# Kernel optimization log

Measured on AMD Instinct MI355X. Metric: run time of the kernel, lower is better.

Reference implementation:

```python
"""Hybrid autoregressive decoder trunk: DEPTH post-norm (DeepNorm) layers.
Each layer:
  x <- LayerNorm(ALPHA * x + M(x)),   x <- LayerNorm(ALPHA * x + SwiGLU(x))
where the token-mixing sublayer M runs three parallel branches on the same input x
(the previous post-LN output), all fed by ONE combined input projection:
  A: chunked causal gMLP spatial gating (chunks of 128 positions, 8 channel groups)
  B: mLSTM matrix memory (4 heads, exponential input gate, sigmoid forget gate,
     running-max stabiliser), evaluated chunkwise-parallel with a scan over chunks
  C: 4-head cross-attention into MEM_LEN fixed memory tokens
Each branch is projected to D_MODEL, scaled by its own per-channel sigmoid gate
(computed from x), summed, and passed through one output projection.
Inputs : x (BATCH, SEQ, D_MODEL), mem (BATCH, MEM_LEN, D_MODEL), per-layer
         parameters stacked along a leading DEPTH axis.
Output : (BATCH, SEQ, D_MODEL).
"""
import jax, jax.numpy as jnp
from jax import lax
import numpy as np

D_MODEL = 2048
BATCH = 4
SEQ = 4096
DEPTH = 4

MEM_LEN = 256
G_CHUNK = 128
G_GROUPS = 8
G_GROUP_DIM = D_MODEL // 16
G_WIDTH = G_GROUPS * G_GROUP_DIM
M_HEADS = 4
M_QK_DIM = D_MODEL // 8
M_V_DIM = D_MODEL // 4
M_QK_WIDTH = M_HEADS * M_QK_DIM
M_V_WIDTH = M_HEADS * M_V_DIM
M_CHUNK = 64
M_CONV = 4
X_HEADS = 4
X_HEAD_DIM = D_MODEL // 8
X_WIDTH = X_HEADS * X_HEAD_DIM
N_BRANCH = 3
D_FF = ((-(-8 * D_MODEL // 3) + 255) // 256) * 256
ALPHA = (2 * DEPTH) ** 0.25
BETA = (8 * DEPTH) ** -0.25
IN_SPLITS = (G_WIDTH, G_WIDTH, 2 * M_QK_WIDTH, M_V_WIDTH, M_V_WIDTH,
             M_HEADS, M_HEADS, X_WIDTH, N_BRANCH * D_MODEL)
IN_WIDTH = sum(IN_SPLITS)
IN_OFFSETS = tuple(int(o) for o in np.cumsum(IN_SPLITS)[:-1])
F_GATE_OFFSET = sum(IN_SPLITS[:6])
LN_EPS = 1e-5


def layer_norm(x, g, b):
    xf = x.astype(jnp.float32)
    mu = jnp.mean(xf, -1, keepdims=True)
    var = jnp.mean(jnp.square(xf - mu), -1, keepdims=True)
    return ((xf - mu) * lax.rsqrt(var + LN_EPS) * g + b).astype(x.dtype)


def head_norm(h):
    hf = h.astype(jnp.float32)
    mu = jnp.mean(hf, -1, keepdims=True)
    var = jnp.mean(jnp.square(hf - mu), -1, keepdims=True)
    return (hf - mu) * lax.rsqrt(var + LN_EPS)


def causal_depthwise_conv(x, w, b):
    k = w.shape[0]
    y = lax.conv_general_dilated(x, w[:, None, :], window_strides=(1,),
                                 padding=[(k - 1, 0)],
                                 dimension_numbers=('NWC', 'WIO', 'NWC'),
                                 feature_group_count=x.shape[-1])
    return y + b


def chunked_spatial_gating(u, v, ln_g, ln_b, w_s, b_s):
    B, S, _ = v.shape
    v = layer_norm(v, ln_g, ln_b)
    vc = v.reshape(B, S // G_CHUNK, G_CHUNK, G_GROUPS, G_GROUP_DIM)
    causal = jnp.tril(jnp.ones((G_CHUNK, G_CHUNK), dtype=bool))
    w = jnp.where(causal, w_s, 0)
    mixed = jnp.einsum('gts,bcsgd->bctgd', w, vc) + b_s.T[None, None, :, :, None]
    return u * mixed.reshape(B, S, G_WIDTH)


def mlstm_chunkwise(q, k, v, i_pre, f_pre):
    B, S, H, dk = q.shape
    dv = v.shape[-1]
    L = M_CHUNK
    NC = S // L
    f32 = jnp.float32

    def to_chunks(t):
        t = t.astype(f32).reshape((B, NC, L, H) + t.shape[3:])
        return jnp.moveaxis(t, (1, 3), (0, 2))

    qc = to_chunks(q)
    kc = to_chunks(k) * (dk ** -0.5)
    vc = to_chunks(v)
    ic = to_chunks(i_pre)
    lfc = to_chunks(jax.nn.log_sigmoid(f_pre.astype(f32)))
    causal = jnp.tril(jnp.ones((L, L), dtype=bool))

    def step(carry, xs):
        C, n, m = carry
        qb, kb, vb, ib, lfb = xs
        b = jnp.cumsum(lfb, axis=-1)
        D = jnp.where(causal, b[..., :, None] - b[..., None, :] + ib[..., None, :], -jnp.inf)
        m_inter = b + m[..., None]
        m_row = jnp.maximum(jnp.max(D, -1), m_inter)
        P = jnp.exp(D - m_row[..., None]) * jnp.einsum('bhtk,bhsk->bhts', qb, kb)
        w_inter = jnp.exp(m_inter - m_row)
        num = (jnp.einsum('bhts,bhsv->bhtv', P, vb)
               + w_inter[..., None] * jnp.einsum('bhtk,bhkv->bhtv', qb, C))
        den = jnp.sum(P, -1) + w_inter * jnp.einsum('bhtk,bhk->bht', qb, n)
        h = num / jnp.maximum(jnp.abs(den), jnp.exp(-m_row))[..., None]
        b_last = b[..., -1]
        g = b_last[..., None] - b + ib
        m_new = jnp.maximum(b_last + m, jnp.max(g, -1))
        w_state = jnp.exp(g - m_new[..., None])
        decay = jnp.exp(b_last + m - m_new)
        C = decay[..., None, None] * C + jnp.einsum('bhs,bhsk,bhsv->bhkv', w_state, kb, vb)
        n = decay[..., None] * n + jnp.einsum('bhs,bhsk->bhk', w_state, kb)
        return (C, n, m_new), h

    init = (jnp.zeros((B, H, dk, dv), f32), jnp.zeros((B, H, dk), f32), jnp.zeros((B, H), f32))
    _, h = lax.scan(step, init, (qc, kc, vc, ic, lfc))
    return jnp.moveaxis(h, (0, 2), (1, 3)).reshape(B, S, H, dv)


def memory_cross_attention(q, k, v):
    s = jnp.einsum('bshd,bmhd->bhsm', q, k).astype(jnp.float32) * (q.shape[-1] ** -0.5)
    p = jax.nn.softmax(s, axis=-1).astype(v.dtype)
    return jnp.einsum('bhsm,bmhd->bshd', p, v)


def token_mixer(x, mem_n, w_in, b_in, g_ln_g, g_ln_b, g_ws, g_bs, m_conv_w, m_conv_b,
                m_norm_g, x_w_kv, w_pa, w_pb, w_pc, w_out):
    B, S, _ = x.shape
    z = x @ w_in + b_in
    zu, zv, zqk, zvm, zo, zi, zf, zqx, zg = jnp.split(z, IN_OFFSETS, axis=-1)
    y_a = chunked_spatial_gating(jax.nn.gelu(zu), jax.nn.gelu(zv), g_ln_g, g_ln_b, g_ws, g_bs)
    qk = jax.nn.silu(causal_depthwise_conv(zqk, m_conv_w, m_conv_b))
    q_m, k_m = jnp.split(qk, 2, axis=-1)
    h = mlstm_chunkwise(q_m.reshape(B, S, M_HEADS, M_QK_DIM), k_m.reshape(B, S, M_HEADS, M_QK_DIM),
                        zvm.reshape(B, S, M_HEADS, M_V_DIM), zi, zf)
    h = head_norm(h).reshape(B, S, M_V_WIDTH) * m_norm_g
    y_b = (jax.nn.sigmoid(zo) * h).astype(x.dtype)
    k_x, v_x = jnp.split(mem_n @ x_w_kv, 2, axis=-1)
    y_c = memory_cross_attention(zqx.reshape(B, S, X_HEADS, X_HEAD_DIM),
                                 k_x.reshape(B, -1, X_HEADS, X_HEAD_DIM),
                                 v_x.reshape(B, -1, X_HEADS, X_HEAD_DIM)).reshape(B, S, X_WIDTH)
    gates = jax.nn.sigmoid(zg).reshape(B, S, N_BRANCH, D_MODEL)
    merged = (gates[:, :, 0] * (y_a @ w_pa) + gates[:, :, 1] * (y_b @ w_pb)
              + gates[:, :, 2] * (y_c @ w_pc))
    return merged @ w_out


def swiglu_ffn(x, w_gu, w_down):
    gate, up = jnp.split(x @ w_gu, 2, axis=-1)
    return (jax.nn.silu(gate) * up) @ w_down


def setup_inputs(seed: int = 0) -> dict:
    key = jax.random.key(seed)
    keys = iter(jax.random.split(key, 32))
    L = DEPTH

    def nrm(shape, scale):
        return scale * jax.random.normal(next(keys), shape, jnp.float32)

    x = nrm((BATCH, SEQ, D_MODEL), 1.0)
    mem = nrm((BATCH, MEM_LEN, D_MODEL), 1.0)
    mem_ln_g = 1.0 + nrm((D_MODEL,), 0.02)
    mem_ln_b = nrm((D_MODEL,), 0.02)
    w_in = nrm((L, D_MODEL, IN_WIDTH), D_MODEL ** -0.5)
    b_in = nrm((L, IN_WIDTH), 0.02)
    f_bias = jnp.linspace(3.0, 6.0, M_HEADS, dtype=jnp.float32)
    b_in = b_in.at[:, F_GATE_OFFSET:F_GATE_OFFSET + M_HEADS].add(f_bias)
    g_ln_g = 1.0 + nrm((L, G_WIDTH), 0.02)
    g_ln_b = nrm((L, G_WIDTH), 0.02)
    g_ws = nrm((L, G_GROUPS, G_CHUNK, G_CHUNK), G_CHUNK ** -0.5)
    g_bs = 1.0 + nrm((L, G_GROUPS, G_CHUNK), 0.02)
    m_conv_w = nrm((L, M_CONV, 2 * M_QK_WIDTH), M_CONV ** -0.5)
    m_conv_b = nrm((L, 2 * M_QK_WIDTH), 0.02)
    m_norm_g = 1.0 + nrm((L, M_V_WIDTH), 0.02)
    x_w_kv = nrm((L, D_MODEL, 2 * X_WIDTH), D_MODEL ** -0.5)
    w_pa = nrm((L, G_WIDTH, D_MODEL), G_WIDTH ** -0.5)
    w_pb = nrm((L, M_V_WIDTH, D_MODEL), M_V_WIDTH ** -0.5)
    w_pc = nrm((L, X_WIDTH, D_MODEL), X_WIDTH ** -0.5)
    w_out = nrm((L, D_MODEL, D_MODEL), BETA * D_MODEL ** -0.5)
    ln1_g = 1.0 + nrm((L, D_MODEL), 0.02)
    ln1_b = nrm((L, D_MODEL), 0.02)
    w_gu = nrm((L, D_MODEL, 2 * D_FF), D_MODEL ** -0.5)
    w_down = nrm((L, D_FF, D_MODEL), BETA * D_FF ** -0.5)
    ln2_g = 1.0 + nrm((L, D_MODEL), 0.02)
    ln2_b = nrm((L, D_MODEL), 0.02)
    return {'x': x, 'mem': mem, 'mem_ln_g': mem_ln_g, 'mem_ln_b': mem_ln_b,
            'w_in': w_in, 'b_in': b_in, 'g_ln_g': g_ln_g, 'g_ln_b': g_ln_b,
            'g_ws': g_ws, 'g_bs': g_bs, 'm_conv_w': m_conv_w, 'm_conv_b': m_conv_b,
            'm_norm_g': m_norm_g, 'x_w_kv': x_w_kv, 'w_pa': w_pa, 'w_pb': w_pb,
            'w_pc': w_pc, 'w_out': w_out, 'ln1_g': ln1_g, 'ln1_b': ln1_b,
            'w_gu': w_gu, 'w_down': w_down, 'ln2_g': ln2_g, 'ln2_b': ln2_b}


def reference(x, mem, mem_ln_g, mem_ln_b, w_in, b_in, g_ln_g, g_ln_b, g_ws, g_bs,
              m_conv_w, m_conv_b, m_norm_g, x_w_kv, w_pa, w_pb, w_pc, w_out,
              ln1_g, ln1_b, w_gu, w_down, ln2_g, ln2_b):
    mem_n = layer_norm(mem, mem_ln_g, mem_ln_b)
    for l in range(DEPTH):
        mix = token_mixer(x, mem_n, w_in[l], b_in[l], g_ln_g[l], g_ln_b[l], g_ws[l], g_bs[l],
                          m_conv_w[l], m_conv_b[l], m_norm_g[l], x_w_kv[l],
                          w_pa[l], w_pb[l], w_pc[l], w_out[l])
        x = layer_norm(ALPHA * x + mix, ln1_g[l], ln1_b[l])
        x = layer_norm(ALPHA * x + swiglu_ffn(x, w_gu[l], w_down[l]), ln2_g[l], ln2_b[l])
    return x
```

## Files before the change

### kernel.hip

```cpp
#include <hip/hip_runtime.h>
#include <cstdio>
#include <cstdint>

#ifndef MK_PER_PHASE
#define MK_PER_PHASE 0
#endif

#define LAS __attribute__((address_space(3)))
#define GAS __attribute__((address_space(1)))
typedef unsigned short bf16_t;
typedef short bf16x8 __attribute__((ext_vector_type(8)));
typedef float f32x4 __attribute__((ext_vector_type(4)));
typedef float f32x2 __attribute__((ext_vector_type(2)));
typedef unsigned u32x4 __attribute__((ext_vector_type(4)));
typedef unsigned u32x2 __attribute__((ext_vector_type(2)));

constexpr int T = 16384, D = 2048, SEQ = 4096, NBATCH = 4, DEPTH = 4, MEMLEN = 256;
constexpr int INW = 15368, ZW = 15360, FF = 5632;
constexpr int ZU = 0, ZV = 1024, ZQK = 2048, ZVM = 4096, ZO = 6144, ZQX = 8192, ZG = 9216;
constexpr int SRC_GATE = 8192;
constexpr float LN_EPS = 1e-5f;
constexpr float ALPHA = 1.681792830507429f;

constexpr size_t MiB = 1u << 20;
// ... 107 lines not shown
    }
    nloc = mine > 0u ? mine : 1u; nx = cnt > 0u ? cnt : 1u;
}
__device__ __forceinline__ void xcd_barrier(const XcdBarrier& b, const int tid_) {
    asm volatile("s_waitcnt vmcnt(0)" ::: "memory");
    __syncthreads();
    if (tid_ == 0) {
        unsigned* bar = b.bar;
        __builtin_amdgcn_s_waitcnt(0);
        unsigned nloc = b.st[0], nx = b.st[1];
        if (nloc == 0u) { xcd_barrier_complete(bar, b.x, nloc, nx); b.st[0] = nloc; b.st[1] = nx; }
        const unsigned old = xb_add(&bar[XB_XSUB(b.x)], 1u);
        const unsigned gen = old / nloc;
        if (old + 1u == (gen + 1u) * nloc) {
            __builtin_amdgcn_fence(__ATOMIC_RELEASE, "agent");
            asm volatile("s_waitcnt vmcnt(0)" ::: "memory");
            const unsigned og = xb_add(&bar[XB_TOP], 1u);
            const unsigned tg = og / nx;
            if (og + 1u == (tg + 1u) * nx) xb_add(&bar[XB_TOPGEN], 1u);
            else XB_SPIN(xb_ld(&bar[XB_TOPGEN]) == tg, bar);
            __builtin_amdgcn_fence(__ATOMIC_ACQUIRE, "agent");
            xb_add(&bar[XB_XGEN(b.x)], 1u);
            asm volatile("s_waitcnt vmcnt(0)" ::: "memory");
        } else {
            XB_SPIN(xb_ld(&bar[XB_XGEN(b.x)]) == gen, bar);
            __builtin_amdgcn_fence(__ATOMIC_ACQUIRE, "agent");
            asm volatile("s_waitcnt vmcnt(0)" ::: "memory");
        }
    }
    __syncthreads();
}

namespace pg8 {
constexpr int BM = 256, BK = 64, HALF = 128, HTB = HALF * BK * 2, STAGE_BYTES = 8 * HTB, NXCD = 8, WGM = 4;
__host__ __device__ __forceinline__ int lds_byte(int r, int c) { const int st = (r >> 4) * 2 + (c >> 5), rr = r & 15, cc = c & 31, ob = rr * 64 + cc * 2; return st * 1024 + (ob ^ (((ob >> 9) & 1) << 5)); }
__host__ __device__ __forceinline__ void stage_rc(int b, int& R, int& C) { const int st = b / 1024, sb = b % 1024, swz = sb ^ (((sb >> 9) & 1) << 5); R = (st >> 1) * 16 + swz / 64; C = (st & 1) * 32 + (swz % 64) / 2; }
__host__ __device__ __forceinline__ int perm32(int rho) { const int n = rho >> 4, i = rho & 15; return 8 * (i >> 2) + 4 * n + (i & 3); }
struct Unit { int pm, pn; };
template <int LDA_, int LDB_, int K_, long A_PM, long A_PN, long B_PB, long B_PN> struct GemmT { const bf16_t* A; const bf16_t* Bt;
    static constexpr int lda = LDA_, ldb = LDB_, K = K_;
    __device__ __forceinline__ const char* a_ptr(const Unit& u) const { return (const char*)(A + (size_t)((long)u.pm * A_PM + (long)u.pn * A_PN)); }
    __device__ __forceinline__ const char* b_ptr(const Unit& u) const { return (const char*)(Bt + (size_t)((long)(u.pm >> 4) * B_PB + (long)u.pn * B_PN)); } };
template <int LDA_, int LDB_, int K_> using GemmStd = GemmT<LDA_, LDB_, K_, 256L * LDA_, 0L, 0L, 256L * LDB_>;
template <int M_, int N_> struct StaticOrder {
    static constexpr int nM = M_ / BM, nN = N_ / BM, nwg = nM * nN;
    int G, c;
    __device__ __forceinline__ void init(int G_, int c_) { G = G_; c = c_; }
    __device__ __forceinline__ bool next(int i, Unit& u) const {
        const int L = i * G + c; if (L >= nwg) return false;
        int wgid = L; { constexpr int q = nwg / NXCD, r = nwg % NXCD; const int xcd = wgid % NXCD, off = wgid / NXCD; wgid = (xcd < r ? xcd * (q + 1) : r * (q + 1) + (xcd - r) * q) + off; }
        constexpr int nig = WGM * nN; const int gid = wgid / nig, fm = gid * WGM, gsz = (nM - fm) < WGM ? (nM - fm) : WGM;
        u.pm = fm + ((wgid % nig) % gsz); u.pn = (wgid % nig) / gsz; return true;
    }
};
template <class Epi, class GemmD, class Sched>
__device__ __forceinline__ void gemm_phase(LAS unsigned char* lds, const GemmD g, const Sched& S, const Epi& E, int tid) {
    asm volatile("" : "+v"(tid));
    const int wid = __builtin_amdgcn_readfirstlane(tid >> 6), lane = tid & 63, wr = wid >> 2, wc = wid & 3, fr = lane & 15, fq = lane >> 4;
    constexpr int K = GemmD::K, nt = K / BK;
    unsigned voffA[2], voffB[2];
#pragma unroll
    for (int i = 0; i < 2; ++i) { int R, C; stage_rc(tid * 16 + i * 8192, R, C); const int Rb = (R & ~31) + perm32(R & 31);
        voffA[i] = (unsigned)(R * GemmD::lda + C) * 2u; voffB[i] = (unsigned)(Rb * GemmD::ldb + C) * 2u; }
    constexpr size_t kstep = (size_t)(BK * 2);
    constexpr size_t hA = (size_t)HALF * GemmD::lda * 2, hB = (size_t)HALF * GemmD::ldb * 2;
    const unsigned ldsw = (unsigned)wid * 1024u;
    const int aoff = lds_byte(wr * 64 + fr, fq * 8), boff = lds_byte(wc * 32 + fr, fq * 8);
#define PG8_SA(b, h) (((b) * 2 + (h)) * HTB)
#define PG8_SB(b, h) ((4 + (b) * 2 + (h)) * HTB)
#define PG8_STAGE(bufoff, gbase, voff) do { _Pragma("unroll") for (int _i = 0; _i < 2; ++_i) \
        __builtin_amdgcn_global_load_lds((const unsigned*)((const char*)(gbase) + (voff)[_i]), (LAS unsigned*)(lds + (bufoff) + ldsw + _i * 8192), 16, 0, 0); } while (0)
#define PG8_LDA(dst, b, h) do { _Pragma("unroll") for (int m = 0; m < 4; ++m) _Pragma("unroll") for (int k = 0; k < 2; ++k) dst[m][k] = *(const LAS bf16x8*)(lds + PG8_SA(b, h) + aoff + m * 2048 + k * 1024); } while (0)
#define PG8_LDB(dst, b, h) do { _Pragma("unroll") for (int n = 0; n < 2; ++n) _Pragma("unroll") for (int k = 0; k < 2; ++k) dst[n][k] = *(const LAS bf16x8*)(lds + PG8_SB(b, h) + boff + n * 2048 + k * 1024); } while (0)
#define PG8_MMA(ai, bj, At, Bt) do { __builtin_amdgcn_s_setprio(1); _Pragma("unroll") for (int m = 0; m < 4; ++m) _Pragma("unroll") for (int n = 0; n < 2; ++n) _Pragma("unroll") for (int k = 0; k < 2; ++k) \
        acc[ai][bj][m][n] = __builtin_amdgcn_mfma_f32_16x16x32_bf16(Bt[n][k], At[m][k], acc[ai][bj][m][n], 0, 0, 0); __builtin_amdgcn_s_setprio(0); } while (0)
#define PG8_WAIT_V(n) asm volatile("s_waitcnt vmcnt(" #n ")" ::: "memory")
#define PG8_WAIT_L(n) asm volatile("s_waitcnt lgkmcnt(" #n ")" ::: "memory")
#define PG8_BAR __builtin_amdgcn_s_barrier()
#define PG8_SCHED __builtin_amdgcn_sched_barrier(0)
    Unit cur, nxt; int ui = 0;
    if (!S.next(0, cur)) return;
    f32x4 acc[2][2][4][2];
#pragma unroll
    for (int a = 0; a < 2; ++a)
#pragma unroll
        for (int b = 0; b < 2; ++b)
#pragma unroll
// ... 470 lines not shown
        PHASE_CTX
        { pg8::GemmQK g{KMEM, WQN}; pg8::StaticOrder<64 * 256, 2048> S; S.init(F.G, F.bid); pg8::EpiQK E{WQK};
          pg8::gemm_phase(F.lds, g, S, E, F.tid); }
        { pg8::GemmVW g{wsb + WS_WL, VMEM}; pg8::StaticOrder<512 * 256, 256> S; S.init(F.G, F.bid); pg8::EpiVW E{wsb};
          pg8::gemm_phase(F.lds, g, S, E, F.tid); }
        for (int i = F.bid * 512 + F.tid; i < DEPTH * 4 * 1024; i += F.G * 512) {
            const int l = i >> 12, b = (i >> 10) & 3, hm = i & 1023, h = hm >> 8, m = hm & 255;
            const bf16_t* kp = KMEM + (size_t)(b * 256 + m) * 4096 + l * 1024 + h * 256; const float* bq = PAR + PAR_BQ + l * 1024 + h * 256; float sm = 0.f;
            for (int d8 = 0; d8 < 256; d8 += 8) { const u32x4 kv = *(const u32x4*)(kp + d8); const f32x4 q0 = *(const f32x4*)(bq + d8), q1 = *(const f32x4*)(bq + d8 + 4);
                sm += bflo(kv.x) * q0[0] + bfhi(kv.x) * q0[1] + bflo(kv.y) * q0[2] + bfhi(kv.y) * q0[3] + bflo(kv.z) * q1[0] + bfhi(kv.z) * q1[1] + bflo(kv.w) * q1[2] + bfhi(kv.w) * q1[3]; }
            BQK[i] = sm * pg8::SCORE_SCALE; }
    }
    GRID_BAR();

    for (int lyr = 0; lyr < DEPTH; ++lyr) {
        const int pb = 2 + 10 * lyr;
#define LAYER_CTX PHASE_CTX int l = lyr; asm volatile("" : "+s"(l)); unsigned char* wl = wsb + WS_WL + (size_t)l * WL_STRIDE; (void)wl;
        if (IN(pb + 0)) {
            LAYER_CTX
            for (int ch = F.gw; ch < 1024; ch += F.ngw) {
                const int bh = ch >> 6, c = ch & 63, b = bh >> 2, h = bh & 3;
                const size_t row = (size_t)b * SEQ + 64 * c + F.lane;
                const float gi = GATES[row * 8 + h], gf = GATES[row * 8 + 4 + h];
                float bc = fminf(gf, 0.f) - log1pf(expf(-fabsf(gf)));
#pragma unroll
                for (int o = 1; o < 64; o <<= 1) { const float y = shup(bc, o, F.lane); if (F.lane >= o) bc += y; }
                const float bv = gi - bc; float pm = bv;
#pragma unroll
                for (int o = 1; o < 64; o <<= 1) { const float y = shup(pm, o, F.lane); if (F.lane >= o) pm = fmaxf(pm, y); }
                const int pos = bh * 4096 + 64 * c + F.lane;
                GS[GS_BCUM + pos] = bc; GS[GS_BV + pos] = bv; GS[GS_PMAX + pos] = pm;
                if (F.lane == 63) { GS[GS_BLAST + ch] = bc; GS[GS_MAXB + ch] = pm; }
            }
            pg8::GemmIn g{XB, (const bf16_t*)(wl + WL_IN), WQK + (size_t)l * 4 * 1024 * D}; pg8::StaticOrder<T, ZW> S; S.init(F.G, F.bid);
            pg8::EpiIn E{Z, BIN + (size_t)l * ZW, BQK + (size_t)l * 4096, (LAS float*)(F.lds + RING_BYTES)};
            pg8::gemm_phase(F.lds, g, S, E, F.tid);
        }
        SEAM(pb + 0);
        if (IN(pb + 1)) {
            LAYER_CTX
            {
                LAS bf16_t* QL = (LAS bf16_t*)F.lds; LAS bf16_t* KL = QL + 64 * 264; LAS bf16_t* PL = KL + 64 * 264;
                LAS float* WSL = (LAS float*)(PL + 64 * 72);
                LAS bf16_t* VTL = (LAS bf16_t*)(WSL + 64);
                const int w = F.wave, fr = F.lane & 15, fq = F.lane >> 4;
                u32x4 zr[11], va[8]; f32x4 cw[4][2], cb2[2]; float bl, mb;
                auto pp_load = [&](int chx) {
                    const int bhx = chx >> 6, cx = chx & 63, bx = bhx >> 2, hx = bhx & 3; const size_t row0x = (size_t)bx * SEQ + 64 * cx;
                    bl = GS[GS_BLAST + bhx * 64 + F.lane]; mb = GS[GS_MAXB + bhx * 64 + F.lane];
                    const int cg = F.tid & 63, rg = F.tid >> 6; const int chz = (cg < 32) ? hx * 256 + 8 * cg : 1024 + hx * 256 + 8 * (cg - 32);
                    const float* cwp = PAR + PAR_CONVW + l * 4 * 2048 + chz; const float* cbp = PAR + PAR_CONVB + l * 2048 + chz;
#pragma unroll
                    for (int j = 0; j < 4; ++j) { cw[j][0] = *(const f32x4*)(cwp + j * 2048); cw[j][1] = *(const f32x4*)(cwp + j * 2048 + 4); }
                    cb2[0] = *(const f32x4*)cbp; cb2[1] = *(const f32x4*)(cbp + 4);
                    const bf16_t* zp = Z + (row0x + 8 * rg) * ZW + ZQK + chz;
#pragma unroll
                    for (int k = 0; k < 11; ++k) { if (k >= 3 || rg > 0 || cx > 0) zr[k] = *(const u32x4*)(zp + (ptrdiff_t)(k - 3) * ZW); else zr[k] = (u32x4){0u, 0u, 0u, 0u}; }
                    const int sx = F.tid & 63, cq = F.tid >> 6; const bf16_t* vp = Z + (row0x + sx) * ZW + ZVM + hx * 512 + 64 * cq;
#pragma unroll
                    for (int q = 0; q < 8; ++q) va[q] = *(const u32x4*)(vp + 8 * q);
                };
                pp_load(F.bid);
                for (int ch = F.bid; ch < 1024; ch += F.G) {
                    const int bh = ch >> 6, c = ch & 63, b = bh >> 2, h = bh & 3; const size_t row0 = (size_t)b * SEQ + 64 * c; const int pos0 = bh * 4096 + 64 * c;
                    float mp = 0.f;
                    for (int cc = 0; cc < c; ++cc) mp = rdlane(bl, cc) + fmaxf(mp, rdlane(mb, cc));
                    const float mm = fmaxf(mp, GS[GS_MAXB + ch]);
                    if (F.tid == 0) GS[GS_MPREV + ch] = mp;
                    if (F.tid < 64) { WSL[F.tid] = expf(GS[GS_BV + pos0 + F.tid] - mm); WIG[(size_t)ch * 256 + F.tid] = expf(mp - fmaxf(GS[GS_PMAX + pos0 + F.tid], mp)); }
                    if (F.tid == 64) WIG[(size_t)ch * 256 + 64] = expf(mp - mm);
                    {
                      const int cg = F.tid & 63, rg = F.tid >> 6;
                      const float osc = (cg < 32) ? 1.0f : 0.0625f;
                      f32x4 zf[11][2];
#pragma unroll
                      for (int k = 0; k < 11; ++k) { zf[k][0] = (f32x4){bflo(zr[k].x), bfhi(zr[k].x), bflo(zr[k].y), bfhi(zr[k].y)}; zf[k][1] = (f32x4){bflo(zr[k].z), bfhi(zr[k].z), bflo(zr[k].w), bfhi(zr[k].w)}; }
                      LAS bf16_t* dst = ((cg < 32) ? QL : KL) + (8 * rg) * 264 + 8 * (cg & 31);
#pragma unroll
                      for (int rr = 0; rr < 8; ++rr) { f32x4 y0 = cb2[0], y1 = cb2[1];
#pragma unroll
                          for (int j = 0; j < 4; ++j) { y0 += cw[j][0] * zf[rr + j][0]; y1 += cw[j][1] * zf[rr + j][1]; }
#pragma unroll
                          for (int e = 0; e < 4; ++e) { y0[e] = y0[e] * fast_sigmoid(y0[e]) * osc; y1[e] = y1[e] * fast_sigmoid(y1[e]) * osc; }
                          u32x4 o; o.x = cvt_pk_bf16(y0[0], y0[1]); o.y = cvt_pk_bf16(y0[2], y0[3]); o.z = cvt_pk_bf16(y1[0], y1[1]); o.w = cvt_pk_bf16(y1[2], y1[3]);
                          *(LAS u32x4*)(dst + rr * 264) = o; } }
                    {
                      const int sx = F.tid & 63, cq = F.tid >> 6;
#pragma unroll
                      for (int q = 0; q < 8; ++q) { const u32x4 a = va[q]; LAS bf16_t* d0 = VTL + (64 * cq + 8 * q) * 72 + sx;
                          d0[0] = (bf16_t)(a.x & 0xffffu); d0[72] = (bf16_t)(a.x >> 16); d0[2 * 72] = (bf16_t)(a.y & 0xffffu); d0[3 * 72] = (bf16_t)(a.y >> 16);
                          d0[4 * 72] = (bf16_t)(a.z & 0xffffu); d0[5 * 72] = (bf16_t)(a.z >> 16); d0[6 * 72] = (bf16_t)(a.w & 0xffffu); d0[7 * 72] = (bf16_t)(a.w >> 16); } }
                    pp_load(ch + F.G < 1024 ? ch + F.G : ch);
                    __syncthreads();
                    const int tb = w >> 1, half = w & 1;
                    bf16x8 qa[8];
#pragma unroll
                    for (int i = 0; i < 8; ++i) qa[i] = *(const LAS bf16x8*)(QL + (16 * tb + fr) * 264 + 32 * i + 8 * fq);
                    { bf16_t* qf = QF + ((size_t)ch * 32 + tb * 8 + 4 * half) * 512 + F.lane * 8;
                      const float wir = expf(mp - fmaxf(GS[GS_PMAX + pos0 + 16 * tb + fr], mp));
#pragma unroll
                      for (int ii = 0; ii < 4; ++ii) { const int i = 4 * half + ii; const LAS bf16_t* qp = QL + (16 * tb + fr) * 264 + 32 * i + 4 * fq;
                          u32x4 o; const u32x2 lo = *(const LAS u32x2*)qp, hi = *(const LAS u32x2*)(qp + 16);
                          o.x = cvt_pk_bf16(bflo(lo.x) * wir, bfhi(lo.x) * wir); o.y = cvt_pk_bf16(bflo(lo.y) * wir, bfhi(lo.y) * wir); o.z = cvt_pk_bf16(bflo(hi.x) * wir, bfhi(hi.x) * wir); o.w = cvt_pk_bf16(bflo(hi.y) * wir, bfhi(hi.y) * wir);
                          *(u32x4*)(qf + ii * 512) = o; } }
                    const f32x4 pm4 = *(const f32x4*)(GS + GS_PMAX + pos0 + 16 * tb + 4 * fq);
#pragma unroll
                    for (int sbi = 0; sbi < 2; ++sbi) { const int sb = 2 * half + sbi; f32x4 acc = (f32x4){0.f, 0.f, 0.f, 0.f};
                        if (sb <= tb) {
#pragma unroll
                            for (int i = 0; i < 8; ++i) { const bf16x8 kb = *(const LAS bf16x8*)(KL + (16 * sb + fr) * 264 + 32 * i + 8 * fq); acc = mfma16(qa[i], kb, acc); }
                            const float Bs = GS[GS_BV + pos0 + 16 * sb + fr]; const int sx = 16 * sb + fr;
#pragma unroll
                            for (int r = 0; r < 4; ++r) { const int t = 16 * tb + 4 * fq + r; const float At = -fmaxf(pm4[r], mp); acc[r] = (sx <= t) ? expf(At + Bs) * acc[r] : 0.f; } }
#pragma unroll
                        for (int r = 0; r < 4; ++r) PL[(16 * tb + 4 * fq + r) * 72 + 16 * sb + fr] = (bf16_t)f2bf(acc[r]); }
                    __syncthreads();
                    { const int i = w & 1; const bf16x8 pf = *(const LAS bf16x8*)(PL + (16 * tb + fr) * 72 + 32 * i + 8 * fq);
                      *(bf16x8*)(PFR + ((size_t)ch * 8 + tb * 2 + i) * 512 + F.lane * 8) = pf; }
#pragma unroll
                    for (int dbi = 0; dbi < 2; ++dbi)
#pragma unroll
                        for (int i = 0; i < 2; ++i) { const int db = 2 * w + dbi; float kv[8];
#pragma unroll
                            for (int j = 0; j < 8; ++j) { const int sx = 32 * i + 8 * fq + j; kv[j] = WSL[sx] * bf2f(KL[sx * 264 + 16 * db + fr]); }
                            u32x4 o; o.x = pk2(kv[0], kv[1]); o.y = pk2(kv[2], kv[3]); o.z = pk2(kv[4], kv[5]); o.w = pk2(kv[6], kv[7]);
// ... 150 lines not shown
                        bf16x8 af[4]; float c1p = 0.f;
#pragma unroll
                        for (int i = 0; i < 4; ++i) { u32x4 o = (u32x4){0u, 0u, 0u, 0u};
                            if (i < nst) { const f32x4 w0 = wa[i][0], w1 = wa[i][1];
                                const LAS float* sp = ST + 32 * i + 8 * fq; const f32x4 m0 = *(const LAS f32x4*)sp, m1 = *(const LAS f32x4*)(sp + 4), q0 = *(const LAS f32x4*)(sp + 128), q1 = *(const LAS f32x4*)(sp + 132);
                                const f32x4 p0 = w0 * q0, p1 = w1 * q1;
                                o.x = pk2(p0[0], p0[1]); o.y = pk2(p0[2], p0[3]); o.z = pk2(p1[0], p1[1]); o.w = pk2(p1[2], p1[3]);
                                c1p += bflo(o.x) * m0[0] + bfhi(o.x) * m0[1] + bflo(o.y) * m0[2] + bfhi(o.y) * m0[3] + bflo(o.z) * m1[0] + bfhi(o.z) * m1[1] + bflo(o.w) * m1[2] + bfhi(o.w) * m1[3]; }
                            af[i] = __builtin_bit_cast(bf16x8, o); }
                        c1p += shx(c1p, 16, F.lane); c1p += shx(c1p, 32, F.lane);
                        if (fq == 0) C1[w * 16 + fr] = c1p;
                        __syncthreads();
                        if (gi < 3) BRA_LOAD_TW(gi + 1);
                        const f32x4 c14 = *(const LAS f32x4*)(C1 + w * 16 + 4 * fq);
                        const f32x4 c24 = *(const f32x4*)(C2A + lg * 128 + 16 * w + 4 * fq), bs4 = *(const f32x4*)(PAR + PAR_GBS + lg * 128 + 16 * w + 4 * fq);
#pragma unroll
                        for (int db = 0; db < 8; ++db) { f32x4 acc = (f32x4){0.f, 0.f, 0.f, 0.f};
#pragma unroll
                            for (int i = 0; i < 4; ++i) if (i < nst) { const bf16x8 bb = *(const LAS bf16x8*)(VT + (16 * db + fr) * 136 + 32 * i + 8 * fq); acc = mfma16(af[i], bb, acc); }
                            const int dcol = gq * 128 + 16 * db + fr; const float gg = PAR[PAR_GLNG + l * 1024 + dcol], bbv = PAR[PAR_GLNB + l * 1024 + dcol];
                            bf16_t* up = Z + (r0 + 16 * w + 4 * fq) * ZW + ZU + dcol;
#pragma unroll
                            for (int r = 0; r < 4; ++r) { const float mixed = gg * (acc[r] - c14[r]) + bbv * c24[r] + bs4[r]; up[(size_t)r * ZW] = (bf16_t)f2bf(bf2f(uvA[db][r]) * mixed); } }
                        asm volatile("" ::: "memory");
                        if (gi < 3) BRA_LOAD_UV(gi + 1, uvA);
                        __syncthreads();
                    }
#undef BRA_LOAD_TW
#undef BRA_LOAD_UV
                }
            }
                __syncthreads();
                { pg8::GemmT<ZW, 1024, 1024, 256L * ZW, 0L, 2048L * 1024, 256L * 1024> g{Z + ZQX, (const bf16_t*)(wsb + (l < 2 ? WS_VW01 + (size_t)l * 16 * MiB : WS_VW23 + (size_t)(l - 2) * 16 * MiB))};
                  pg8::StaticOrder<T, D> S; S.init(176, F.bid - 80); pg8::EpiGate<0> E{Z + ZG + 4096, MRG};
                  pg8::gemm_phase(F.lds, g, S, E, F.tid); }
            }
        }
        GRID_BAR();
        if (IN(pb + 2)) {
            LAYER_CTX
            for (int it0 = F.gw; it0 < T * 4; it0 += 4 * F.ngw) {
                u32x4 hw[4], ow[4]; float g0_[4], g1_[4], g2_[4], dnr[4]; f32x4 ga[4], gb[4];
#pragma unroll
                for (int q = 0; q < 4; ++q) { const int it = it0 + q * F.ngw; const size_t r = (size_t)(it >> 2); const int hq = it & 3; const int c0 = hq * 512 + 8 * F.lane;
                    hw[q] = *(const u32x4*)(HRAW + r * 2048 + c0); ow[q] = *(const u32x4*)(Z + r * ZW + ZO + c0);
                    const int bh = (int)(r >> 12) * 4 + hq, tp = (int)(r & 4095), pos = bh * 4096 + tp;
                    g0_[q] = GS[GS_BCUM + pos]; g1_[q] = GS[GS_PMAX + pos]; g2_[q] = GS[GS_MPREV + bh * 64 + (tp >> 6)]; dnr[q] = DEN[r * 4 + hq];
                    ga[q] = *(const f32x4*)(PAR + PAR_MNG + l * 2048 + c0); gb[q] = *(const f32x4*)(PAR + PAR_MNG + l * 2048 + c0 + 4); }
#pragma unroll
                for (int q = 0; q < 4; ++q) { const int it = it0 + q * F.ngw; const size_t r = (size_t)(it >> 2); const int hq = it & 3; const int c0 = hq * 512 + 8 * F.lane;
                    f32x4 a = (f32x4){bflo(hw[q].x), bfhi(hw[q].x), bflo(hw[q].y), bfhi(hw[q].y)}, b4 = (f32x4){bflo(hw[q].z), bfhi(hw[q].z), bflo(hw[q].w), bfhi(hw[q].w)};
                    { const float mrow = g0_[q] + fmaxf(g1_[q], g2_[q]); const float dn = 1.f / fmaxf(fabsf(dnr[q]), expf(-mrow)); a = a * dn; b4 = b4 * dn; }
                    const float mean = wave_sum((a.x + a.y) + (a.z + a.w) + (b4.x + b4.y) + (b4.z + b4.w), F.lane) * (1.f / 512.f);
                    const f32x4 da = a - mean, db = b4 - mean;
                    const float var = wave_sum((da.x * da.x + da.y * da.y) + (da.z * da.z + da.w * da.w) + (db.x * db.x + db.y * db.y) + (db.z * db.z + db.w * db.w), F.lane) * (1.f / 512.f);
                    const float rstd = 1.f / sqrtf(var + LN_EPS);
                    const f32x4 ya = da * rstd * ga[q], yb = db * rstd * gb[q]; const u32x4 o4 = ow[q];
                    u32x4 w; w.x = pk2(ya.x * bflo(o4.x), ya.y * bfhi(o4.x)); w.y = pk2(ya.z * bflo(o4.y), ya.w * bfhi(o4.y)); w.z = pk2(yb.x * bflo(o4.z), yb.y * bfhi(o4.z)); w.w = pk2(yb.z * bflo(o4.w), yb.w * bfhi(o4.w));
                    *(u32x4*)(Z + r * ZW + ZO + c0) = w; }
            }
        }
        SEAM(pb + 2);
        if (IN(pb + 4)) {
            LAYER_CTX
            int og = (F.bid >> 3) & 1; asm volatile("" : "+s"(og));
            if (og == 0) {
                { pg8::GemmStd<ZW, 1024, 1024> g{Z + ZU, (const bf16_t*)(wl + WL_PA)}; pg8::StaticOrder<T, D> S; S.init(F.G, F.bid); pg8::EpiGate<1> E{Z + ZG, MRG};
                  pg8::gemm_phase(F.lds, g, S, E, F.tid); }
                { pg8::GemmStd<ZW, 2048, 2048> g{Z + ZO, (const bf16_t*)(wl + WL_PB)}; pg8::StaticOrder<T, D> S; S.init(F.G, F.bid); pg8::EpiGate<1> E{Z + ZG + 2048, MRG};
                  pg8::gemm_phase(F.lds, g, S, E, F.tid); }
            } else {
                { pg8::GemmStd<ZW, 2048, 2048> g{Z + ZO, (const bf16_t*)(wl + WL_PB)}; pg8::StaticOrder<T, D> S; S.init(F.G, F.bid); pg8::EpiGate<1> E{Z + ZG + 2048, MRG};
                  pg8::gemm_phase(F.lds, g, S, E, F.tid); }
                { pg8::GemmStd<ZW, 1024, 1024> g{Z + ZU, (const bf16_t*)(wl + WL_PA)}; pg8::StaticOrder<T, D> S; S.init(F.G, F.bid); pg8::EpiGate<1> E{Z + ZG, MRG};
                  pg8::gemm_phase(F.lds, g, S, E, F.tid); }
            }
        }
        SEAM(pb + 4);
        if (IN(pb + 5)) {
            LAYER_CTX
            pg8::GemmStd<D, D, D> g{MRG, (const bf16_t*)(wl + WL_OUT)}; pg8::StaticOrder<T, D> S; S.init(F.G, F.bid);
            pg8::EpiResid E{PF, STAT, l ? PAR + PAR_LN2G + (l - 1) * D : PAR + PAR_ONE, l ? PAR + PAR_LN2B + (l - 1) * D : PAR + PAR_ZERO};
            pg8::gemm_phase(F.lds, g, S, E, F.tid);
        }
        SEAM(pb + 5);
        if (IN(pb + 6)) {
            LAYER_CTX
            { f32x4 va[8], vb[8]; int m = F.gw; row_load(PF + (size_t)m * D, va, F.lane);
              for (; m < T; m += F.ngw) { const int mn = (m + F.ngw < T) ? m + F.ngw : m; row_load(PF + (size_t)mn * D, vb, F.lane);
                  row_finish(va, true, PAR + PAR_LN1G + l * D, PAR + PAR_LN1B + l * D, nullptr, XB + (size_t)m * D, nullptr, nullptr, nullptr, F.lane, STAT + 2 * (size_t)m);
#pragma unroll
                  for (int j = 0; j < 8; ++j) va[j] = vb[j]; } }
        }
        SEAM(pb + 6);
        if (IN(pb + 7)) {
            LAYER_CTX
            pg8::GemmStd<D, D, D> g{XB, (const bf16_t*)(wl + WL_GU)}; pg8::StaticOrder<T, 2 * FF> S; S.init(F.G, F.bid); pg8::EpiSwiglu E{HFF};
            pg8::gemm_phase(F.lds, g, S, E, F.tid);
        }
        SEAM(pb + 7);
        if (IN(pb + 8)) {
            LAYER_CTX
            pg8::GemmStd<FF, FF, FF> g{HFF, (const bf16_t*)(wl + WL_DN)}; pg8::StaticOrder<T, D> S; S.init(F.G, F.bid); pg8::EpiResid E{PF, STAT, PAR + PAR_LN1G + l * D, PAR + PAR_LN1B + l * D};
            pg8::gemm_phase(F.lds, g, S, E, F.tid);
        }
        SEAM(pb + 8);
        if (IN(pb + 9)) {
            LAYER_CTX
            const bool lastl = (l == DEPTH - 1);
            if (!lastl) load_gate_w(F, WG + (size_t)(l + 1) * 8 * D);
            { f32x4 va[8], vb[8]; int m = F.gw; row_load(PF + (size_t)m * D, va, F.lane);
              for (; m < T; m += F.ngw) { const int mn = (m + F.ngw < T) ? m + F.ngw : m; row_load(PF + (size_t)mn * D, vb, F.lane);
                  row_finish(va, true, PAR + PAR_LN2G + l * D, PAR + PAR_LN2B + l * D, lastl ? args.out + (size_t)m * D : nullptr, lastl ? nullptr : XB + (size_t)m * D,
                             (const LAS float*)F.lds, lastl ? nullptr : PAR + PAR_GBIAS + (l + 1) * 8, lastl ? nullptr : GATES + (size_t)m * 8, F.lane, STAT + 2 * (size_t)m);
#pragma unroll
                  for (int j = 0; j < 8; ++j) va[j] = vb[j]; } }
            __syncthreads();
        }
        if (lyr != DEPTH - 1) GRID_BAR();
    }
#undef IN
#undef SEAM
#undef GRID_BAR
#undef PHASE_CTX
#undef LAYER_CTX
#undef WG
#undef BIN
#undef GATES
#undef STAT
#undef MEMN
#undef KMEM
#undef VMEM
#undef WQK
#undef WQN
#undef BQK
#undef WKT
#undef WVT
#undef PAR
#undef XF
#undef PF
#undef XB
#undef Z
#undef HFF
#undef MRG
#undef HRAW
// ... 39 lines not shown
```

Baseline: 10.83 ms.

## Remap work distribution for XCD-local L2 reuse across persistent kernel phases

Changes the GEMM tile ordering: a larger group-M swizzle for some GEMMs, a rotated N order for the input projection and a reversed N order for the gate/up GEMM, while the other GEMMs keep group size 4. The mLSTM chunk loop, the head-norm loop and the LayerNorm row loops change from a grid-stride assignment to contiguous blocks keyed by XCD (bid & 7), so each XCD touches a contiguous slab of rows. The aim is to raise L2 hit rates by keeping producer and consumer data on the same XCD and by ordering tiles so each phase starts where the previous one's data is still cached. The fixed block indexing assumes a specific grid size (for example 256 workgroups, 8 waves each), so it would break if G changed.

After: 10.73 ms, median of 2. About the same (-1.0%).

```diff
diff --git a/kernel.hip b/kernel.hip
--- a/kernel.hip
+++ b/kernel.hip
@@ -163,7 +163,7 @@
 }
 
 namespace pg8 {
-constexpr int BM = 256, BK = 64, HALF = 128, HTB = HALF * BK * 2, STAGE_BYTES = 8 * HTB, NXCD = 8, WGM = 4;
+constexpr int BM = 256, BK = 64, HALF = 128, HTB = HALF * BK * 2, STAGE_BYTES = 8 * HTB, NXCD = 8, WGM = 8;
 __host__ __device__ __forceinline__ int lds_byte(int r, int c) { const int st = (r >> 4) * 2 + (c >> 5), rr = r & 15, cc = c & 31, ob = rr * 64 + cc * 2; return st * 1024 + (ob ^ (((ob >> 9) & 1) << 5)); }
 __host__ __device__ __forceinline__ void stage_rc(int b, int& R, int& C) { const int st = b / 1024, sb = b % 1024, swz = sb ^ (((sb >> 9) & 1) << 5); R = (st >> 1) * 16 + swz / 64; C = (st & 1) * 32 + (swz % 64) / 2; }
 __host__ __device__ __forceinline__ int perm32(int rho) { const int n = rho >> 4, i = rho & 15; return 8 * (i >> 2) + 4 * n + (i & 3); }
@@ -173,17 +173,23 @@
     __device__ __forceinline__ const char* a_ptr(const Unit& u) const { return (const char*)(A + (size_t)((long)u.pm * A_PM + (long)u.pn * A_PN)); }
     __device__ __forceinline__ const char* b_ptr(const Unit& u) const { return (const char*)(Bt + (size_t)((long)(u.pm >> 4) * B_PB + (long)u.pn * B_PN)); } };
 template <int LDA_, int LDB_, int K_> using GemmStd = GemmT<LDA_, LDB_, K_, 256L * LDA_, 0L, 0L, 256L * LDB_>;
-template <int M_, int N_> struct StaticOrder {
+template <int M_, int N_, int WGM_ = WGM> struct StaticOrder {
     static constexpr int nM = M_ / BM, nN = N_ / BM, nwg = nM * nN;
     int G, c;
     __device__ __forceinline__ void init(int G_, int c_) { G = G_; c = c_; }
     __device__ __forceinline__ bool next(int i, Unit& u) const {
         const int L = i * G + c; if (L >= nwg) return false;
         int wgid = L; { constexpr int q = nwg / NXCD, r = nwg % NXCD; const int xcd = wgid % NXCD, off = wgid / NXCD; wgid = (xcd < r ? xcd * (q + 1) : r * (q + 1) + (xcd - r) * q) + off; }
-        constexpr int nig = WGM * nN; const int gid = wgid / nig, fm = gid * WGM, gsz = (nM - fm) < WGM ? (nM - fm) : WGM;
+        constexpr int nig = WGM_ * nN; const int gid = wgid / nig, fm = gid * WGM_, gsz = (nM - fm) < WGM_ ? (nM - fm) : WGM_;
         u.pm = fm + ((wgid % nig) % gsz); u.pn = (wgid % nig) / gsz; return true;
     }
 };
+template <int M_, int N_, int WGM_, int ROT_> struct RotOrder { StaticOrder<M_, N_, WGM_> S;
+    __device__ __forceinline__ void init(int G_, int c_) { S.init(G_, c_); }
+    __device__ __forceinline__ bool next(int i, Unit& u) const { const bool ok = S.next(i, u); const int p = u.pn + ROT_; u.pn = p >= N_ / BM ? p - N_ / BM : p; return ok; } };
+template <int M_, int N_, int WGM_> struct RevOrder { StaticOrder<M_, N_, WGM_> S;
+    __device__ __forceinline__ void init(int G_, int c_) { S.init(G_, c_); }
+    __device__ __forceinline__ bool next(int i, Unit& u) const { const bool ok = S.next(i, u); u.pn = N_ / BM - 1 - u.pn; return ok; } };
 template <class Epi, class GemmD, class Sched>
 __device__ __forceinline__ void gemm_phase(LAS unsigned char* lds, const GemmD g, const Sched& S, const Epi& E, int tid) {
     asm volatile("" : "+v"(tid));
@@ -720,7 +726,7 @@
                 GS[GS_BCUM + pos] = bc; GS[GS_BV + pos] = bv; GS[GS_PMAX + pos] = pm;
                 if (F.lane == 63) { GS[GS_BLAST + ch] = bc; GS[GS_MAXB + ch] = pm; }
             }
-            pg8::GemmIn g{XB, (const bf16_t*)(wl + WL_IN), WQK + (size_t)l * 4 * 1024 * D}; pg8::StaticOrder<T, ZW> S; S.init(F.G, F.bid);
+            pg8::GemmIn g{XB, (const bf16_t*)(wl + WL_IN), WQK + (size_t)l * 4 * 1024 * D}; pg8::RotOrder<T, ZW, 8, 24> S; S.init(F.G, F.bid);
             pg8::EpiIn E{Z, BIN + (size_t)l * ZW, BQK + (size_t)l * 4096, (LAS float*)(F.lds + RING_BYTES)};
             pg8::gemm_phase(F.lds, g, S, E, F.tid);
         }
@@ -748,8 +754,9 @@
 #pragma unroll
                     for (int q = 0; q < 8; ++q) va[q] = *(const u32x4*)(vp + 8 * q);
                 };
-                pp_load(F.bid);
-                for (int ch = F.bid; ch < 1024; ch += F.G) {
+                const int chb_ = 128 * (F.bid & 7) + 4 * (F.bid >> 3);
+                pp_load(chb_);
+                for (int ch = chb_; ch < chb_ + 4; ++ch) {
                     const int bh = ch >> 6, c = ch & 63, b = bh >> 2, h = bh & 3; const size_t row0 = (size_t)b * SEQ + 64 * c; const int pos0 = bh * 4096 + 64 * c;
                     float mp = 0.f;
                     for (int cc = 0; cc < c; ++cc) mp = rdlane(bl, cc) + fmaxf(mp, rdlane(mb, cc));
@@ -778,7 +785,7 @@
                       for (int q = 0; q < 8; ++q) { const u32x4 a = va[q]; LAS bf16_t* d0 = VTL + (64 * cq + 8 * q) * 72 + sx;
                           d0[0] = (bf16_t)(a.x & 0xffffu); d0[72] = (bf16_t)(a.x >> 16); d0[2 * 72] = (bf16_t)(a.y & 0xffffu); d0[3 * 72] = (bf16_t)(a.y >> 16);
                           d0[4 * 72] = (bf16_t)(a.z & 0xffffu); d0[5 * 72] = (bf16_t)(a.z >> 16); d0[6 * 72] = (bf16_t)(a.w & 0xffffu); d0[7 * 72] = (bf16_t)(a.w >> 16); } }
-                    pp_load(ch + F.G < 1024 ? ch + F.G : ch);
+                    pp_load(ch + 1 < chb_ + 4 ? ch + 1 : ch);
                     __syncthreads();
                     const int tb = w >> 1, half = w & 1;
                     bf16x8 qa[8];
@@ -995,23 +1002,24 @@
             }
                 __syncthreads();
                 { pg8::GemmT<ZW, 1024, 1024, 256L * ZW, 0L, 2048L * 1024, 256L * 1024> g{Z + ZQX, (const bf16_t*)(wsb + (l < 2 ? WS_VW01 + (size_t)l * 16 * MiB : WS_VW23 + (size_t)(l - 2) * 16 * MiB))};
-                  pg8::StaticOrder<T, D> S; S.init(176, F.bid - 80); pg8::EpiGate<0> E{Z + ZG + 4096, MRG};
+                  pg8::StaticOrder<T, D, 4> S; S.init(176, F.bid - 80); pg8::EpiGate<0> E{Z + ZG + 4096, MRG};
                   pg8::gemm_phase(F.lds, g, S, E, F.tid); }
             }
         }
         GRID_BAR();
         if (IN(pb + 2)) {
             LAYER_CTX
-            for (int it0 = F.gw; it0 < T * 4; it0 += 4 * F.ngw) {
+            const int xb_ = 8192 * (F.bid & 7) + (F.bid >> 3) * 8 + F.wave;
+            for (int it0 = 0; it0 < 32; it0 += 4) {
                 u32x4 hw[4], ow[4]; float g0_[4], g1_[4], g2_[4], dnr[4]; f32x4 ga[4], gb[4];
 #pragma unroll
-                for (int q = 0; q < 4; ++q) { const int it = it0 + q * F.ngw; const size_t r = (size_t)(it >> 2); const int hq = it & 3; const int c0 = hq * 512 + 8 * F.lane;
+                for (int q = 0; q < 4; ++q) { const int it = xb_ + 256 * (it0 + q); const size_t r = (size_t)(it >> 2); const int hq = it & 3; const int c0 = hq * 512 + 8 * F.lane;
                     hw[q] = *(const u32x4*)(HRAW + r * 2048 + c0); ow[q] = *(const u32x4*)(Z + r * ZW + ZO + c0);
                     const int bh = (int)(r >> 12) * 4 + hq, tp = (int)(r & 4095), pos = bh * 4096 + tp;
                     g0_[q] = GS[GS_BCUM + pos]; g1_[q] = GS[GS_PMAX + pos]; g2_[q] = GS[GS_MPREV + bh * 64 + (tp >> 6)]; dnr[q] = DEN[r * 4 + hq];
                     ga[q] = *(const f32x4*)(PAR + PAR_MNG + l * 2048 + c0); gb[q] = *(const f32x4*)(PAR + PAR_MNG + l * 2048 + c0 + 4); }
 #pragma unroll
-                for (int q = 0; q < 4; ++q) { const int it = it0 + q * F.ngw; const size_t r = (size_t)(it >> 2); const int hq = it & 3; const int c0 = hq * 512 + 8 * F.lane;
+                for (int q = 0; q < 4; ++q) { const int it = xb_ + 256 * (it0 + q); const size_t r = (size_t)(it >> 2); const int hq = it & 3; const int c0 = hq * 512 + 8 * F.lane;
                     f32x4 a = (f32x4){bflo(hw[q].x), bfhi(hw[q].x), bflo(hw[q].y), bfhi(hw[q].y)}, b4 = (f32x4){bflo(hw[q].z), bfhi(hw[q].z), bflo(hw[q].w), bfhi(hw[q].w)};
                     { const float mrow = g0_[q] + fmaxf(g1_[q], g2_[q]); const float dn = 1.f / fmaxf(fabsf(dnr[q]), expf(-mrow)); a = a * dn; b4 = b4 * dn; }
                     const float mean = wave_sum((a.x + a.y) + (a.z + a.w) + (b4.x + b4.y) + (b4.z + b4.w), F.lane) * (1.f / 512.f);
@@ -1028,29 +1036,29 @@
             LAYER_CTX
             int og = (F.bid >> 3) & 1; asm volatile("" : "+s"(og));
             if (og == 0) {
-                { pg8::GemmStd<ZW, 1024, 1024> g{Z + ZU, (const bf16_t*)(wl + WL_PA)}; pg8::StaticOrder<T, D> S; S.init(F.G, F.bid); pg8::EpiGate<1> E{Z + ZG, MRG};
+                { pg8::GemmStd<ZW, 1024, 1024> g{Z + ZU, (const bf16_t*)(wl + WL_PA)}; pg8::StaticOrder<T, D, 4> S; S.init(F.G, F.bid); pg8::EpiGate<1> E{Z + ZG, MRG};
                   pg8::gemm_phase(F.lds, g, S, E, F.tid); }
-                { pg8::GemmStd<ZW, 2048, 2048> g{Z + ZO, (const bf16_t*)(wl + WL_PB)}; pg8::StaticOrder<T, D> S; S.init(F.G, F.bid); pg8::EpiGate<1> E{Z + ZG + 2048, MRG};
+                { pg8::GemmStd<ZW, 2048, 2048> g{Z + ZO, (const bf16_t*)(wl + WL_PB)}; pg8::StaticOrder<T, D, 4> S; S.init(F.G, F.bid); pg8::EpiGate<1> E{Z + ZG + 2048, MRG};
                   pg8::gemm_phase(F.lds, g, S, E, F.tid); }
             } else {
-                { pg8::GemmStd<ZW, 2048, 2048> g{Z + ZO, (const bf16_t*)(wl + WL_PB)}; pg8::StaticOrder<T, D> S; S.init(F.G, F.bid); pg8::EpiGate<1> E{Z + ZG + 2048, MRG};
+                { pg8::GemmStd<ZW, 2048, 2048> g{Z + ZO, (const bf16_t*)(wl + WL_PB)}; pg8::StaticOrder<T, D, 4> S; S.init(F.G, F.bid); pg8::EpiGate<1> E{Z + ZG + 2048, MRG};
                   pg8::gemm_phase(F.lds, g, S, E, F.tid); }
-                { pg8::GemmStd<ZW, 1024, 1024> g{Z + ZU, (const bf16_t*)(wl + WL_PA)}; pg8::StaticOrder<T, D> S; S.init(F.G, F.bid); pg8::EpiGate<1> E{Z + ZG, MRG};
+                { pg8::GemmStd<ZW, 1024, 1024> g{Z + ZU, (const bf16_t*)(wl + WL_PA)}; pg8::StaticOrder<T, D, 4> S; S.init(F.G, F.bid); pg8::EpiGate<1> E{Z + ZG, MRG};
                   pg8::gemm_phase(F.lds, g, S, E, F.tid); }
             }
         }
         SEAM(pb + 4);
         if (IN(pb + 5)) {
             LAYER_CTX
-            pg8::GemmStd<D, D, D> g{MRG, (const bf16_t*)(wl + WL_OUT)}; pg8::StaticOrder<T, D> S; S.init(F.G, F.bid);
+            pg8::GemmStd<D, D, D> g{MRG, (const bf16_t*)(wl + WL_OUT)}; pg8::StaticOrder<T, D, 4> S; S.init(F.G, F.bid);
             pg8::EpiResid E{PF, STAT, l ? PAR + PAR_LN2G + (l - 1) * D : PAR + PAR_ONE, l ? PAR + PAR_LN2B + (l - 1) * D : PAR + PAR_ZERO};
             pg8::gemm_phase(F.lds, g, S, E, F.tid);
         }
         SEAM(pb + 5);
         if (IN(pb + 6)) {
             LAYER_CTX
-            { f32x4 va[8], vb[8]; int m = F.gw; row_load(PF + (size_t)m * D, va, F.lane);
-              for (; m < T; m += F.ngw) { const int mn = (m + F.ngw < T) ? m + F.ngw : m; row_load(PF + (size_t)mn * D, vb, F.lane);
+            { f32x4 va[8], vb[8]; const int mb_ = 2048 * (F.bid & 7) + (F.bid >> 3) * 8 + F.wave; int m = mb_; row_load(PF + (size_t)m * D, va, F.lane);
+              for (int k_ = 0; k_ < 8; ++k_, m += 256) { const int mn = (k_ < 7) ? m + 256 : m; row_load(PF + (size_t)mn * D, vb, F.lane);
                   row_finish(va, true, PAR + PAR_LN1G + l * D, PAR + PAR_LN1B + l * D, nullptr, XB + (size_t)m * D, nullptr, nullptr, nullptr, F.lane, STAT + 2 * (size_t)m);
 #pragma unroll
                   for (int j = 0; j < 8; ++j) va[j] = vb[j]; } }
@@ -1058,13 +1066,13 @@
         SEAM(pb + 6);
         if (IN(pb + 7)) {
             LAYER_CTX
-            pg8::GemmStd<D, D, D> g{XB, (const bf16_t*)(wl + WL_GU)}; pg8::StaticOrder<T, 2 * FF> S; S.init(F.G, F.bid); pg8::EpiSwiglu E{HFF};
+            pg8::GemmStd<D, D, D> g{XB, (const bf16_t*)(wl + WL_GU)}; pg8::RevOrder<T, 2 * FF, 8> S; S.init(F.G, F.bid); pg8::EpiSwiglu E{HFF};
             pg8::gemm_phase(F.lds, g, S, E, F.tid);
         }
         SEAM(pb + 7);
         if (IN(pb + 8)) {
             LAYER_CTX
-            pg8::GemmStd<FF, FF, FF> g{HFF, (const bf16_t*)(wl + WL_DN)}; pg8::StaticOrder<T, D> S; S.init(F.G, F.bid); pg8::EpiResid E{PF, STAT, PAR + PAR_LN1G + l * D, PAR + PAR_LN1B + l * D};
+            pg8::GemmStd<FF, FF, FF> g{HFF, (const bf16_t*)(wl + WL_DN)}; pg8::StaticOrder<T, D, 4> S; S.init(F.G, F.bid); pg8::EpiResid E{PF, STAT, PAR + PAR_LN1G + l * D, PAR + PAR_LN1B + l * D};
             pg8::gemm_phase(F.lds, g, S, E, F.tid);
         }
         SEAM(pb + 8);
@@ -1072,8 +1080,8 @@
             LAYER_CTX
             const bool lastl = (l == DEPTH - 1);
             if (!lastl) load_gate_w(F, WG + (size_t)(l + 1) * 8 * D);
-            { f32x4 va[8], vb[8]; int m = F.gw; row_load(PF + (size_t)m * D, va, F.lane);
-              for (; m < T; m += F.ngw) { const int mn = (m + F.ngw < T) ? m + F.ngw : m; row_load(PF + (size_t)mn * D, vb, F.lane);
+            { f32x4 va[8], vb[8]; const int mb_ = 2048 * (F.bid & 7) + (F.bid >> 3) * 8 + F.wave; int m = mb_; row_load(PF + (size_t)m * D, va, F.lane);
+              for (int k_ = 0; k_ < 8; ++k_, m += 256) { const int mn = (k_ < 7) ? m + 256 : m; row_load(PF + (size_t)mn * D, vb, F.lane);
                   row_finish(va, true, PAR + PAR_LN2G + l * D, PAR + PAR_LN2B + l * D, lastl ? args.out + (size_t)m * D : nullptr, lastl ? nullptr : XB + (size_t)m * D,
                              (const LAS float*)F.lds, lastl ? nullptr : PAR + PAR_GBIAS + (l + 1) * 8, lastl ? nullptr : GATES + (size_t)m * 8, F.lane, STAT + 2 * (size_t)m);
 #pragma unroll
```
